# Optimization experiments

Measured on AMD Instinct MI355X. Metric: run time of the kernel, lower is better.

The kernel has to match this reference:

```python
"""Hybrid streaming-encoder residual layer (DEPTH layers, here 1).

Per layer (all mixers chunk-causal with CHUNK=64):
  x = x + 1/2 * SwiGLU_1(RMSNorm(x))                      (macaron half-step FFN)
  h = RMSNorm(x) @ W_in     -> columns partitioned into
        [u (512) | v (512) | c_q (256) | c_kv (128) | k_rope (32)]
  head group A: chunked spatial-gating MLP (gMLP), 4 channel groups x 128 ch,
        y_A = gelu(u) * (W_s[g] (masked 128x128) @ RMSNorm(gelu(v)) + b[g])
  head group B: multi-head latent attention (8 heads, q/kv low-rank latents,
        decoupled shared rotary key, per-head QK RMSNorm), block-causal chunk mask
  x = x + concat(RMSNorm(y_A), RMSNorm(y_B)) @ W_out
  x = x + 1/2 * SwiGLU_2(RMSNorm(x))                      (macaron half-step FFN)
  x = RMSNorm(x)                                          (block output norm)

Inputs:  x (BATCH, SEQ, D_MODEL) float32, positions (BATCH, SEQ) int32,
         per-layer parameters stacked along a leading DEPTH axis.
Output:  (BATCH, SEQ, D_MODEL).
"""
import jax, jax.numpy as jnp
from jax import lax

D_MODEL = 1024
BATCH = 16
SEQ = 4096
DEPTH = 1

CHUNK = 64
GMLP_BLOCK = 128
GMLP_GROUPS = 4
GMLP_GROUP_WIDTH = 128
GMLP_WIDTH = GMLP_GROUPS * GMLP_GROUP_WIDTH
MLA_HEADS = 8
QK_NOPE_DIM = 64
QK_ROPE_DIM = 32
QK_HEAD_DIM = QK_NOPE_DIM + QK_ROPE_DIM
V_HEAD_DIM = 64
Q_LORA_RANK = 256
KV_LORA_RANK = 128
MLA_WIDTH = MLA_HEADS * V_HEAD_DIM
MIX_WIDTH = GMLP_WIDTH + MLA_WIDTH
ROPE_THETA = 10000.0
Q_BLOCK = 128
IN_PROJ_OFFSETS = (512, 1024, 1280, 1408)
IN_PROJ_WIDTH = 1440
FFN_HIDDEN = 2816
RMS_EPS = 1e-6


def rmsnorm(x, g):
    xf = x.astype(jnp.float32)
    y = xf * lax.rsqrt(jnp.mean(xf * xf, axis=-1, keepdims=True) + RMS_EPS)
    return (y * g.astype(jnp.float32)).astype(x.dtype)


def swiglu(h, w_gate, w_up, w_down):
    return (jax.nn.silu(h @ w_gate) * (h @ w_up)) @ w_down


def rope_tables(positions):
    inv_freq = ROPE_THETA ** (-jnp.arange(0, QK_ROPE_DIM, 2, dtype=jnp.float32) / QK_ROPE_DIM)
    ang = positions.astype(jnp.float32)[..., None] * inv_freq
    return jnp.cos(ang)[:, :, None, :], jnp.sin(ang)[:, :, None, :]


def apply_rope(x, cos, sin):
    xf = x.astype(jnp.float32)
    half = QK_ROPE_DIM // 2
    x1, x2 = xf[..., :half], xf[..., half:]
    return jnp.concatenate([x1 * cos - x2 * sin, x2 * cos + x1 * sin], axis=-1).astype(x.dtype)


def gmlp_mixer(u, v, v_norm, w_s, b_s):
    B, S, _ = u.shape
    nb = S // GMLP_BLOCK
    u = jax.nn.gelu(u)
    v = rmsnorm(jax.nn.gelu(v).reshape(B, S, GMLP_GROUPS, GMLP_GROUP_WIDTH), v_norm)
    v = v.reshape(B, nb, GMLP_BLOCK, GMLP_GROUPS, GMLP_GROUP_WIDTH)
    pos = jnp.arange(GMLP_BLOCK)
    mask = (pos[None, :] // CHUNK) <= (pos[:, None] // CHUNK)
    w = jnp.where(mask[None], w_s, jnp.zeros_like(w_s))
    mixed = jnp.einsum('gij,bnjgc->bnigc', w, v) + b_s.T[None, None, :, :, None]
    return u * mixed.reshape(B, S, GMLP_WIDTH)


def block_causal_attention(q, k, v):
    B, S, H, Dq = q.shape
    nqb = S // Q_BLOCK
    q_blocks = (q * (Dq ** -0.5)).reshape(B, nqb, Q_BLOCK, H, Dq).transpose(1, 0, 2, 3, 4)
    k_chunk = jnp.arange(S) // CHUNK

    def one_block(args):
        qb, idx = args
        q_chunk = (idx * Q_BLOCK + jnp.arange(Q_BLOCK)) // CHUNK
        mask = k_chunk[None, :] <= q_chunk[:, None]
        s = jnp.einsum('bqhd,bkhd->bhqk', qb, k).astype(jnp.float32)
        s = jnp.where(mask[None, None], s, -1e30)
        p = jax.nn.softmax(s, axis=-1).astype(v.dtype)
        return jnp.einsum('bhqk,bkhd->bqhd', p, v)

    out = lax.map(one_block, (q_blocks, jnp.arange(nqb)))
    return out.transpose(1, 0, 2, 3, 4).reshape(B, S, H, v.shape[-1])


def mla_mixer(c_q, c_kv, k_rope, cos, sin, q_latent_norm, w_uq, kv_latent_norm, w_ukv,
              q_head_norm, k_head_norm):
    B, S, _ = c_q.shape
    q = (rmsnorm(c_q, q_latent_norm) @ w_uq).reshape(B, S, MLA_HEADS, QK_HEAD_DIM)
    kv = (rmsnorm(c_kv, kv_latent_norm) @ w_ukv).reshape(B, S, MLA_HEADS, QK_NOPE_DIM + V_HEAD_DIM)
    k_nope, v = kv[..., :QK_NOPE_DIM], kv[..., QK_NOPE_DIM:]
    k_r = jnp.broadcast_to(k_rope[:, :, None, :], (B, S, MLA_HEADS, QK_ROPE_DIM))
    k = jnp.concatenate([k_nope, k_r], axis=-1)
    q = rmsnorm(q, q_head_norm)
    k = rmsnorm(k, k_head_norm)
    q = jnp.concatenate([q[..., :QK_NOPE_DIM], apply_rope(q[..., QK_NOPE_DIM:], cos, sin)], axis=-1)
    k = jnp.concatenate([k[..., :QK_NOPE_DIM], apply_rope(k[..., QK_NOPE_DIM:], cos, sin)], axis=-1)
    out = block_causal_attention(q, k, v)
    return out.reshape(B, S, MLA_WIDTH)


def setup_inputs(seed: int = 0) -> dict:
    key = jax.random.key(seed)
    ks = jax.random.split(key, 32)
    f32 = jnp.float32

    def w(k, shape, fan_in):
        return jax.random.normal(k, shape, f32) * (fan_in ** -0.5)

    def gain(k, shape):
        return 1.0 + 0.01 * jax.random.normal(k, shape, f32)

    L = DEPTH
    x = jax.random.normal(ks[0], (BATCH, SEQ, D_MODEL), f32)
    offsets = jax.random.randint(ks[1], (BATCH, 1), 0, 64, dtype=jnp.int32) * CHUNK
    positions = (offsets + jnp.arange(SEQ, dtype=jnp.int32)[None, :]).astype(jnp.int32)
    return {
        "x": x,
        "positions": positions,
        "ffn1_norm": gain(ks[2], (L, D_MODEL)),
        "ffn1_w_gate": w(ks[3], (L, D_MODEL, FFN_HIDDEN), D_MODEL),
        "ffn1_w_up": w(ks[4], (L, D_MODEL, FFN_HIDDEN), D_MODEL),
        "ffn1_w_down": w(ks[5], (L, FFN_HIDDEN, D_MODEL), FFN_HIDDEN),
        "mix_norm": gain(ks[6], (L, D_MODEL)),
        "w_in": w(ks[7], (L, D_MODEL, IN_PROJ_WIDTH), D_MODEL),
        "gmlp_v_norm": gain(ks[8], (L, GMLP_GROUPS, GMLP_GROUP_WIDTH)),
        "gmlp_w_s": w(ks[9], (L, GMLP_GROUPS, GMLP_BLOCK, GMLP_BLOCK), GMLP_BLOCK),
        "gmlp_b_s": gain(ks[10], (L, GMLP_GROUPS, GMLP_BLOCK)),
        "q_latent_norm": gain(ks[11], (L, Q_LORA_RANK)),
        "w_uq": w(ks[12], (L, Q_LORA_RANK, MLA_HEADS * QK_HEAD_DIM), Q_LORA_RANK),
        "kv_latent_norm": gain(ks[13], (L, KV_LORA_RANK)),
        "w_ukv": w(ks[14], (L, KV_LORA_RANK, MLA_HEADS * (QK_NOPE_DIM + V_HEAD_DIM)), KV_LORA_RANK),
        "q_head_norm": gain(ks[15], (L, QK_HEAD_DIM)),
        "k_head_norm": gain(ks[16], (L, QK_HEAD_DIM)),
        "gmlp_out_norm": gain(ks[17], (L, GMLP_WIDTH)),
        "mla_out_norm": gain(ks[18], (L, MLA_WIDTH)),
        "w_out": w(ks[19], (L, MIX_WIDTH, D_MODEL), MIX_WIDTH),
        "ffn2_norm": gain(ks[20], (L, D_MODEL)),
        "ffn2_w_gate": w(ks[21], (L, D_MODEL, FFN_HIDDEN), D_MODEL),
        "ffn2_w_up": w(ks[22], (L, D_MODEL, FFN_HIDDEN), D_MODEL),
        "ffn2_w_down": w(ks[23], (L, FFN_HIDDEN, D_MODEL), FFN_HIDDEN),
        "final_norm": gain(ks[24], (L, D_MODEL)),
    }


def reference(x, positions, ffn1_norm, ffn1_w_gate, ffn1_w_up, ffn1_w_down, mix_norm, w_in,
              gmlp_v_norm, gmlp_w_s, gmlp_b_s, q_latent_norm, w_uq, kv_latent_norm, w_ukv,
              q_head_norm, k_head_norm, gmlp_out_norm, mla_out_norm, w_out,
              ffn2_norm, ffn2_w_gate, ffn2_w_up, ffn2_w_down, final_norm):
    cos, sin = rope_tables(positions)
    o1, o2, o3, o4 = IN_PROJ_OFFSETS
    for l in range(DEPTH):
        x = x + 0.5 * swiglu(rmsnorm(x, ffn1_norm[l]), ffn1_w_gate[l], ffn1_w_up[l], ffn1_w_down[l])
        h = rmsnorm(x, mix_norm[l]) @ w_in[l]
        u, v = h[..., :o1], h[..., o1:o2]
        c_q, c_kv, k_rope = h[..., o2:o3], h[..., o3:o4], h[..., o4:]
        y_a = gmlp_mixer(u, v, gmlp_v_norm[l], gmlp_w_s[l], gmlp_b_s[l])
        y_b = mla_mixer(c_q, c_kv, k_rope, cos, sin, q_latent_norm[l], w_uq[l],
                        kv_latent_norm[l], w_ukv[l], q_head_norm[l], k_head_norm[l])
        y = jnp.concatenate([rmsnorm(y_a, gmlp_out_norm[l]), rmsnorm(y_b, mla_out_norm[l])], axis=-1)
        x = x + y @ w_out[l]
        x = x + 0.5 * swiglu(rmsnorm(x, ffn2_norm[l]), ffn2_w_gate[l], ffn2_w_up[l], ffn2_w_down[l])
        x = rmsnorm(x, final_norm[l])
    return x
```

## Files before the change

kernel.hip:

```cpp
#include <hip/hip_runtime.h>
#include <hip/hip_cooperative_groups.h>
#include <cstdio>
#include <cstdint>
namespace cg = cooperative_groups;
#ifndef MK_COOP
#define MK_COOP 1
#endif
__device__ __forceinline__ int opaque_tid() { int t = threadIdx.x; asm volatile("" : "+v"(t)); return t; }
namespace pg8 {
#define PG8_LAS __attribute__((address_space(3)))
typedef unsigned short bf16_t;
typedef short bf16x8 __attribute__((ext_vector_type(8)));
typedef float f32x4 __attribute__((ext_vector_type(4)));
typedef unsigned u32x4 __attribute__((ext_vector_type(4)));
constexpr int BM = 256, BK = 64, HALF = 128, HTB = HALF * BK * 2  , STAGE_BYTES = 8 * HTB, NXCD = 8, WGM = 4;

__host__ __device__ __forceinline__ int lds_byte(int r, int c) { const int st = (r >> 4) * 2 + (c >> 5), rr = r & 15, cc = c & 31, ob = rr * 64 + cc * 2; return st * 1024 + (ob ^ (((ob >> 9) & 1) << 5)); }
__host__ __device__ __forceinline__ void stage_rc(int b, int& R, int& C) { const int st = b / 1024, sb = b % 1024, swz = sb ^ (((sb >> 9) & 1) << 5); R = (st >> 1) * 16 + swz / 64; C = (st & 1) * 32 + (swz % 64) / 2; }
__host__ __device__ __forceinline__ int perm32(int rho) { const int n = rho >> 4, i = rho & 15; return 8 * (i >> 2) + 4 * n + (i & 3); }

struct Unit { int pm, pn; };
struct Gemm { const bf16_t* A; const bf16_t* Bt; int M, N, K; };

struct StaticOrder {
// ... 127 lines not shown
#undef PG8_MMA
#undef PG8_WAIT_V
#undef PG8_WAIT_L
#undef PG8_BAR
#undef PG8_SCHED
}
}

#define LAS __attribute__((address_space(3)))
typedef unsigned short bf16_t;
typedef short bf16x8 __attribute__((ext_vector_type(8)));
typedef float f32x2 __attribute__((ext_vector_type(2)));
typedef float f32x4 __attribute__((ext_vector_type(4)));
typedef float f32x16 __attribute__((ext_vector_type(16)));
typedef unsigned u32x2 __attribute__((ext_vector_type(2)));
typedef unsigned u32x4 __attribute__((ext_vector_type(4)));


constexpr int M = 65536, SEQ = 4096, D = 1024, FF = 2816, NGU = 2 * FF, NINP = 1536, NIN = 1440;
constexpr float EPS = 1e-6f;
constexpr int LDS_BYTES = 135168;
constexpr size_t MiB = 1u << 20;
constexpr size_t WS_WGU1 = 0, WS_WD1 = 11 * MiB, WS_WGU2 = 17 * MiB, WS_WD2 = 28 * MiB, WS_WIN = 34 * MiB, WS_WOUT = 37 * MiB,
                 WS_WUQ = 39 * MiB, WS_WUKV = 40 * MiB, WS_WSM = 41 * MiB, WS_COS = 42 * MiB, WS_SIN = 46 * MiB;
constexpr size_t WS_BAR = 52 * MiB;
constexpr size_t WS_SS = 50 * MiB;
constexpr size_t WS_XN = 64 * MiB;
constexpr size_t WS_HID = 192 * MiB;
constexpr size_t WS_GU = 192 * MiB, WS_GV = 256 * MiB, WS_CQN = 448 * MiB, WS_CKVN = 480 * MiB, WS_KR = 496 * MiB;
constexpr size_t WS_QRAW = 544 * MiB, WS_KVRAW = 640 * MiB, WS_QF = 768 * MiB, WS_KF = 864 * MiB, WS_VT = 960 * MiB, WS_END = 1024 * MiB;
constexpr size_t WS_Y = WS_KVRAW;

struct Params { const float* in[25]; float* out; unsigned char* ws; int ph_lo, ph_hi; };

__device__ __forceinline__ unsigned cvt_pk(float lo, float hi) { unsigned r; asm volatile("v_cvt_pk_bf16_f32 %0, %1, %2" : "=v"(r) : "v"(lo), "v"(hi)); return r; }
__device__ __forceinline__ float bflo(unsigned w) { return __builtin_bit_cast(float, w << 16); }
__device__ __forceinline__ float bfhi(unsigned w) { return __builtin_bit_cast(float, w & 0xffff0000u); }
__device__ __forceinline__ float bf2f(bf16_t h) { return __builtin_bit_cast(float, (unsigned)h << 16); }
__device__ __forceinline__ float wave_sum(float v) {
#pragma unroll
    for (int o = 1; o < 64; o <<= 1) v += __shfl_xor(v, o);
    return v;
}
__device__ __forceinline__ float silu_f(float g) { return g * __builtin_amdgcn_rcpf(1.f + __builtin_amdgcn_exp2f(-1.4426950408889634f * g)); }
__device__ __forceinline__ float gelu_f(float x) {
    const float t = x * (1.f + 0.044715f * x * x);
    return x * __builtin_amdgcn_rcpf(1.f + __builtin_amdgcn_exp2f(-2.3022081986f * t));
}
__device__ __forceinline__ float sq4(f32x4 a) { return (a.x * a.x + a.y * a.y) + (a.z * a.z + a.w * a.w); }
__device__ __forceinline__ u32x4 pack8(f32x4 a, f32x4 b) { u32x4 o; o.x = cvt_pk(a.x, a.y); o.y = cvt_pk(a.z, a.w); o.z = cvt_pk(b.x, b.y); o.w = cvt_pk(b.z, b.w); return o; }


__device__ __forceinline__ float rstd_of(const float* SS, int row, float invw) { return 1.0f / sqrtf(SS[row] * invw + EPS); }
__device__ __forceinline__ void row_stat_add(float* SS, int row, float v, int fq) {
    v += __shfl_xor(v, 16); v += __shfl_xor(v, 32);
    if (fq == 0) unsafeAtomicAdd(SS + row, v);
}
template <bool SCALE> struct EpiSwiglu {
    static constexpr bool PERM = true, AFTER_DRAIN = false; static constexpr int MIDK = 0;
    bf16_t* H; const float* SS;
    __device__ __forceinline__ void operator()(const f32x4 (&acc)[2][2][4][2], const pg8::Unit& u, int wr, int wc, int fr, int fq) const {
        const int row0 = u.pm * 256 + wr * 64 + fr, col0 = u.pn * 128 + wc * 32 + 8 * fq;
        bf16_t* hb = H + (size_t)u.pm * 256 * FF + (size_t)(col0 >> 6) * (256 * 64) + (col0 & 63);
#pragma unroll
        for (int ai = 0; ai < 2; ++ai)
#pragma unroll
            for (int m = 0; m < 4; ++m) {
                const int row = row0 + ai * 128 + m * 16;
                const float r = SCALE ? rstd_of(SS, row, 1.f / 1024.f) : 1.f;
                const f32x4 g0 = acc[ai][0][m][0] * r, g1 = acc[ai][0][m][1] * r, u0 = acc[ai][1][m][0] * r, u1 = acc[ai][1][m][1] * r;
                f32x4 h0, h1;
                h0.x = silu_f(g0.x) * u0.x; h0.y = silu_f(g0.y) * u0.y; h0.z = silu_f(g0.z) * u0.z; h0.w = silu_f(g0.w) * u0.w;
                h1.x = silu_f(g1.x) * u1.x; h1.y = silu_f(g1.y) * u1.y; h1.z = silu_f(g1.z) * u1.z; h1.w = silu_f(g1.w) * u1.w;
                *(u32x4*)(hb + (wr * 64 + fr + ai * 128 + m * 16) * 64) = pack8(h0, h1);
            }
    }
};
template <bool RF32> struct EpiResid {
    static constexpr bool PERM = true, AFTER_DRAIN = false; static constexpr int MIDK = 0;
    const float* R; bf16_t* X; float* SS; float s;
    __device__ __forceinline__ void operator()(const f32x4 (&acc)[2][2][4][2], const pg8::Unit& u, int wr, int wc, int fr, int fq) const {
        const int row0 = u.pm * 256 + wr * 64 + fr, col0 = u.pn * 256 + wc * 32 + 8 * fq;
#pragma unroll
        for (int ai = 0; ai < 2; ++ai) {
            f32x4 r0[4][2], r1[4][2];
#pragma unroll
            for (int m = 0; m < 4; ++m)
#pragma unroll
                for (int bj = 0; bj < 2; ++bj) {
                    const size_t idx = (size_t)(row0 + ai * 128 + m * 16) * D + col0 + bj * 128;
                    if (RF32) { r0[m][bj] = *(const f32x4*)(R + idx); r1[m][bj] = *(const f32x4*)(R + idx + 4); }
                    else { const u32x4 w = *(const u32x4*)(X + idx); r0[m][bj] = (f32x4){bflo(w.x), bfhi(w.x), bflo(w.y), bfhi(w.y)}; r1[m][bj] = (f32x4){bflo(w.z), bfhi(w.z), bflo(w.w), bfhi(w.w)}; }
                }
            asm volatile("" ::: "memory");
#pragma unroll
            for (int m = 0; m < 4; ++m) {
                const int row = row0 + ai * 128 + m * 16; float ssq = 0.f;
#pragma unroll
                for (int bj = 0; bj < 2; ++bj) {
                    const size_t idx = (size_t)row * D + col0 + bj * 128;
                    const f32x4 v0 = r0[m][bj] + acc[ai][bj][m][0] * s, v1 = r1[m][bj] + acc[ai][bj][m][1] * s;
                    ssq += sq4(v0) + sq4(v1);
                    *(u32x4*)(X + idx) = pack8(v0, v1);
                }
                row_stat_add(SS, row, ssq, fq);
            }
        }
    }
};
struct EpiResidY {
    static constexpr bool PERM = true, AFTER_DRAIN = false; static constexpr int MIDK = 8;
    bf16_t* X; float* SS; const float* SSB; const LAS float* F;
    __device__ __forceinline__ void mid(f32x4 (&acc)[2][2][4][2], const pg8::Unit& u, int wr, int wc, int fr, int fq) const {
#pragma unroll
        for (int ai = 0; ai < 2; ++ai)
#pragma unroll
            for (int m = 0; m < 4; ++m) {
                const float f = F[wr * 64 + fr + ai * 128 + m * 16];
#pragma unroll
                for (int bj = 0; bj < 2; ++bj) { acc[ai][bj][m][0] = acc[ai][bj][m][0] * f; acc[ai][bj][m][1] = acc[ai][bj][m][1] * f; }
            }
    }
    __device__ __forceinline__ void operator()(const f32x4 (&acc)[2][2][4][2], const pg8::Unit& u, int wr, int wc, int fr, int fq) const {
        const int row0 = u.pm * 256 + wr * 64 + fr, col0 = u.pn * 256 + wc * 32 + 8 * fq;
#pragma unroll
        for (int ai = 0; ai < 2; ++ai) {
            u32x4 rw[4][2]; float rbv[4];
#pragma unroll
            for (int m = 0; m < 4; ++m) { rbv[m] = SSB[row0 + ai * 128 + m * 16];
#pragma unroll
                for (int bj = 0; bj < 2; ++bj) rw[m][bj] = *(const u32x4*)(X + (size_t)(row0 + ai * 128 + m * 16) * D + col0 + bj * 128); }
            asm volatile("" ::: "memory");
#pragma unroll
            for (int m = 0; m < 4; ++m) {
                const int row = row0 + ai * 128 + m * 16; float ssq = 0.f;
                const float rb = 1.0f / sqrtf(rbv[m] * (1.f / 512.f) + EPS);
#pragma unroll
                for (int bj = 0; bj < 2; ++bj) {
                    const size_t idx = (size_t)row * D + col0 + bj * 128;
                    const u32x4 w = rw[m][bj];
                    const f32x4 r0 = {bflo(w.x), bfhi(w.x), bflo(w.y), bfhi(w.y)}, r1 = {bflo(w.z), bfhi(w.z), bflo(w.w), bfhi(w.w)};
                    const f32x4 v0 = r0 + acc[ai][bj][m][0] * rb, v1 = r1 + acc[ai][bj][m][1] * rb;
                    ssq += sq4(v0) + sq4(v1);
                    *(u32x4*)(X + idx) = pack8(v0, v1);
                }
                row_stat_add(SS, row, ssq, fq);
            }
        }
    }
};
struct OrderY : pg8::StaticOrder {
    const float* SSA; const float* SSB; LAS float* F;
    __device__ __forceinline__ void a_ready(const pg8::Unit& u) const {
        const int t = threadIdx.x;
        if (t < 256) { const int row = u.pm * 256 + t; F[t] = sqrtf((SSB[row] * (1.f / 512.f) + EPS) / (SSA[row] * (1.f / 512.f) + EPS)); }
    }
};
struct EpiH {
    static constexpr bool PERM = true, AFTER_DRAIN = false; static constexpr int MIDK = 0;
    bf16_t* GU; bf16_t* GV; bf16_t* CQ; bf16_t* CKV; float* KR; const float* SS1; float* SSQ; float* SSKV;
    __device__ __forceinline__ void operator()(const f32x4 (&acc)[2][2][4][2], const pg8::Unit& u, int wr, int wc, int fr, int fq) const {
        const int row0 = u.pm * 256 + wr * 64 + fr, colw = wc * 32 + 8 * fq;
        if (u.pn < 4) {
            bf16_t* dst = (u.pn < 2 ? GU : GV) + (u.pn & 1) * 256 + colw;
#pragma unroll
            for (int ai = 0; ai < 2; ++ai)
#pragma unroll
                for (int m = 0; m < 4; ++m) {
                    const int row = row0 + ai * 128 + m * 16; const float r = rstd_of(SS1, row, 1.f / 1024.f);
#pragma unroll
                    for (int bj = 0; bj < 2; ++bj) {
                        const f32x4 a = acc[ai][bj][m][0] * r, b = acc[ai][bj][m][1] * r;
                        f32x4 ga, gb; ga.x = gelu_f(a.x); ga.y = gelu_f(a.y); ga.z = gelu_f(a.z); ga.w = gelu_f(a.w);
                        gb.x = gelu_f(b.x); gb.y = gelu_f(b.y); gb.z = gelu_f(b.z); gb.w = gelu_f(b.w);
                        *(u32x4*)(dst + (size_t)row * 512 + bj * 128) = pack8(ga, gb);
                    }
                }
        } else if (u.pn == 4) {
#pragma unroll
            for (int ai = 0; ai < 2; ++ai)
#pragma unroll
                for (int m = 0; m < 4; ++m) {
                    const int row = row0 + ai * 128 + m * 16; const float r = rstd_of(SS1, row, 1.f / 1024.f); float ssq = 0.f;
#pragma unroll
                    for (int bj = 0; bj < 2; ++bj) {
                        const f32x4 a = acc[ai][bj][m][0] * r, b = acc[ai][bj][m][1] * r; ssq += sq4(a) + sq4(b);
                        *(u32x4*)(CQ + (size_t)row * 256 + bj * 128 + colw) = pack8(a, b);
                    }
                    row_stat_add(SSQ, row, ssq, fq);
                }
        } else {
#pragma unroll
            for (int ai = 0; ai < 2; ++ai)
#pragma unroll
                for (int m = 0; m < 4; ++m) {
                    const int row = row0 + ai * 128 + m * 16; const float r = rstd_of(SS1, row, 1.f / 1024.f);
                    const f32x4 a = acc[ai][0][m][0] * r, b = acc[ai][0][m][1] * r;
                    *(u32x4*)(CKV + (size_t)row * 128 + colw) = pack8(a, b);
                    row_stat_add(SSKV, row, sq4(a) + sq4(b), fq);
                    if (wc == 0) { float* d = KR + (size_t)row * 32 + 8 * fq; *(f32x4*)d = acc[ai][1][m][0] * r; *(f32x4*)(d + 4) = acc[ai][1][m][1] * r; }
                }
        }
    }
};
struct EpiPlain {
    static constexpr bool PERM = true, AFTER_DRAIN = false; static constexpr int MIDK = 0;
    bf16_t* O; int ldc; const float* SS; float invw;
    __device__ __forceinline__ void operator()(const f32x4 (&acc)[2][2][4][2], const pg8::Unit& u, int wr, int wc, int fr, int fq) const {
        const int row0 = u.pm * 256 + wr * 64 + fr, col0 = u.pn * 256 + wc * 32 + 8 * fq;
#pragma unroll
        for (int ai = 0; ai < 2; ++ai)
#pragma unroll
            for (int m = 0; m < 4; ++m) {
                const int row = row0 + ai * 128 + m * 16; const float r = rstd_of(SS, row, invw);
#pragma unroll
                for (int bj = 0; bj < 2; ++bj)
                    *(u32x4*)(O + (size_t)row * ldc + col0 + bj * 128) = pack8(acc[ai][bj][m][0] * r, acc[ai][bj][m][1] * r);
            }
    }
};

__device__ __forceinline__ void tr_tile(const float* W, int ldw, const float* gain, bf16_t* dst, int dpitch, int mode, int tile, int nb, LAS float* scr, int lane) {
    const int kb = tile / nb, nbi = tile - kb * nb, k0 = kb * 64, n0 = nbi * 32;
    float wv[32];
#pragma unroll
    for (int i = 0; i < 32; ++i) wv[i] = W[(size_t)(k0 + 2 * i + (lane >> 5)) * ldw + n0 + (lane & 31)];
    if (gain) {
#pragma unroll
        for (int i = 0; i < 32; ++i) wv[i] *= gain[k0 + 2 * i + (lane >> 5)];
    }
#pragma unroll
// ... 33 lines not shown
    }
    LAS float* scr = (LAS float*)lds + wave * (64 * 33);
    constexpr int T_GU = 16 * 88, T_DN = 44 * 32, T_IN = 16 * 45, T_UQ = 4 * 24, T_UKV = 2 * 32, T_OUT = 8 * 32;
    constexpr int NT = 4 * T_GU + 2 * T_DN + T_IN + T_UQ + T_UKV + 2 * T_OUT;
    for (int it = gw; it < NT; it += NGW) {
        int r = it;
        if (r < T_GU) { tr_tile(p.in[3], FF, p.in[2], (bf16_t*)(ws + WS_WGU1), D, 1, r, 88, scr, lane); continue; } r -= T_GU;
        if (r < T_GU) { tr_tile(p.in[4], FF, p.in[2], (bf16_t*)(ws + WS_WGU1), D, 2, r, 88, scr, lane); continue; } r -= T_GU;
        if (r < T_GU) { tr_tile(p.in[21], FF, p.in[20], (bf16_t*)(ws + WS_WGU2), D, 1, r, 88, scr, lane); continue; } r -= T_GU;
        if (r < T_GU) { tr_tile(p.in[22], FF, p.in[20], (bf16_t*)(ws + WS_WGU2), D, 2, r, 88, scr, lane); continue; } r -= T_GU;
        if (r < T_DN) { tr_tile(p.in[5], D, nullptr, (bf16_t*)(ws + WS_WD1), FF, 0, r, 32, scr, lane); continue; } r -= T_DN;
        if (r < T_DN) { tr_tile(p.in[23], D, nullptr, (bf16_t*)(ws + WS_WD2), FF, 0, r, 32, scr, lane); continue; } r -= T_DN;
        if (r < T_IN) { tr_tile(p.in[7], NIN, p.in[6], (bf16_t*)(ws + WS_WIN), D, 0, r, 45, scr, lane); continue; } r -= T_IN;
        if (r < T_UQ) { tr_tile(p.in[12], 768, p.in[11], (bf16_t*)(ws + WS_WUQ), 256, 0, r, 24, scr, lane); continue; } r -= T_UQ;
        if (r < T_UKV) { tr_tile(p.in[14], 1024, p.in[13], (bf16_t*)(ws + WS_WUKV), 128, 0, r, 32, scr, lane); continue; } r -= T_UKV;
        if (r < T_OUT) { tr_tile(p.in[19], D, p.in[17], (bf16_t*)(ws + WS_WOUT), D, 0, r, 32, scr, lane); continue; } r -= T_OUT;
        tr_tile(p.in[19] + (size_t)512 * D, D, p.in[18], (bf16_t*)(ws + WS_WOUT) + 512, D, 0, r, 32, scr, lane);
    }
    const int gt = blockIdx.x * 512 + tid, NGT = G * 512;
    { f32x4* z = (f32x4*)(ws + WS_SS); const f32x4 zero = {0.f, 0.f, 0.f, 0.f};
      for (int i = gt; i < 7 * M / 4; i += NGT) z[i] = zero; }
    { u32x4* z = (u32x4*)((bf16_t*)(ws + WS_WIN) + (size_t)NIN * D); const u32x4 zero = {0u, 0u, 0u, 0u};
      for (int i = gt; i < (NINP - NIN) * D / 8; i += NGT) z[i] = zero; }
    { bf16_t* wsm = (bf16_t*)(ws + WS_WSM);
      for (int i = gt; i < 4 * 128 * 128 / 2; i += NGT) { const int e = 2 * i, ii = (e >> 7) & 127, jj = e & 127;
          const f32x2 v = *(const f32x2*)(p.in[9] + e); const bool keep = (jj >> 6) <= (ii >> 6);
          *(unsigned*)(wsm + e) = keep ? cvt_pk(v.x, v.y) : 0u; } }
    { float* ct = (float*)(ws + WS_COS); float* st = (float*)(ws + WS_SIN); const int* pos = (const int*)p.in[1];
      for (int i = gt; i < M * 16; i += NGT) { const int f = i & 15;
          const float inv = exp2f(-(float)f * (13.287712379549449f / 16.f));
          const float ang = (float)pos[i >> 4] * inv;
          double rev = (double)ang * 0.15915494309189535; rev -= rint(rev);
          const float rr = (float)(rev * 6.283185307179586);
          ct[i] = cosf(rr); st[i] = sinf(rr); } }
}

__device__ __forceinline__ void ynorm_phase(bf16_t* Y, int G) {
    const int tid_ = opaque_tid(), lane = tid_ & 63, gw = blockIdx.x * 8 + (tid_ >> 6), NGW = G * 8;
    for (int m = gw; m < M; m += 4 * NGW) {
        u32x4 a[4], b[4];
#pragma unroll
        for (int k = 0; k < 4; ++k) { const int mm = (m + k * NGW < M) ? m + k * NGW : m; const bf16_t* y = Y + (size_t)mm * 1024;
            a[k] = *(const u32x4*)(y + 8 * lane); b[k] = *(const u32x4*)(y + 512 + 8 * lane); }
#pragma unroll
        for (int k = 0; k < 4; ++k) { const int mm = m + k * NGW; if (mm < M) {
            bf16_t* y = Y + (size_t)mm * 1024;
            const f32x4 a0 = {bflo(a[k].x), bfhi(a[k].x), bflo(a[k].y), bfhi(a[k].y)}, a1 = {bflo(a[k].z), bfhi(a[k].z), bflo(a[k].w), bfhi(a[k].w)};
            const f32x4 b0 = {bflo(b[k].x), bfhi(b[k].x), bflo(b[k].y), bfhi(b[k].y)}, b1 = {bflo(b[k].z), bfhi(b[k].z), bflo(b[k].w), bfhi(b[k].w)};
            const float sa = wave_sum(sq4(a0) + sq4(a1)), sb = wave_sum(sq4(b0) + sq4(b1));
            const float ra = 1.0f / sqrtf(sa * (1.f / 512.f) + EPS), rb = 1.0f / sqrtf(sb * (1.f / 512.f) + EPS);
            *(u32x4*)(y + 8 * lane) = pack8(a0 * ra, a1 * ra); *(u32x4*)(y + 512 + 8 * lane) = pack8(b0 * rb, b1 * rb); } }
    }
}
__device__ __forceinline__ void final_phase(const bf16_t* X, const float* SS, const float* gain, float* out, int G) {
    const int tid_ = opaque_tid(), lane = tid_ & 63, gw = blockIdx.x * 8 + (tid_ >> 6), NGW = G * 8;
    const f32x4* g4 = (const f32x4*)gain;
    const f32x4 ga0 = g4[2 * lane], ga1 = g4[2 * lane + 1], gb0 = g4[128 + 2 * lane], gb1 = g4[129 + 2 * lane];
    for (int m = gw; m < M; m += 4 * NGW) {
        u32x4 a[4], b[4]; float sv[4];
#pragma unroll
        for (int k = 0; k < 4; ++k) { const int mm = (m + k * NGW < M) ? m + k * NGW : m; const bf16_t* x = X + (size_t)mm * D;
            a[k] = *(const u32x4*)(x + 8 * lane); b[k] = *(const u32x4*)(x + 512 + 8 * lane); sv[k] = SS[mm]; }
#pragma unroll
        for (int k = 0; k < 4; ++k) { const int mm = m + k * NGW; if (mm < M) {
            f32x4* o4 = (f32x4*)(out + (size_t)mm * D);
            const float r = 1.0f / sqrtf(sv[k] * (1.f / 1024.f) + EPS);
            const f32x4 a0 = {bflo(a[k].x), bfhi(a[k].x), bflo(a[k].y), bfhi(a[k].y)}, a1 = {bflo(a[k].z), bfhi(a[k].z), bflo(a[k].w), bfhi(a[k].w)};
            const f32x4 b0 = {bflo(b[k].x), bfhi(b[k].x), bflo(b[k].y), bfhi(b[k].y)}, b1 = {bflo(b[k].z), bfhi(b[k].z), bflo(b[k].w), bfhi(b[k].w)};
            o4[2 * lane] = a0 * r * ga0; o4[2 * lane + 1] = a1 * r * ga1; o4[128 + 2 * lane] = b0 * r * gb0; o4[129 + 2 * lane] = b1 * r * gb1; } }
    }
}

constexpr float QSCALE = 0.10206207261596577f * 1.4426950408889634f;
__device__ __forceinline__ void finalize_phase(const Params& p, LAS unsigned char* lds, int G) {
    unsigned char* ws = p.ws;
    const int tid = opaque_tid(), lane = tid & 63, wave = tid >> 6, gw = blockIdx.x * 8 + wave, NGW = G * 8;
    const bf16_t* QRAW = (const bf16_t*)(ws + WS_QRAW); const bf16_t* KVRAW = (const bf16_t*)(ws + WS_KVRAW); const float* KR = (const float*)(ws + WS_KR);
    const float* COS = (const float*)(ws + WS_COS); const float* SIN = (const float*)(ws + WS_SIN);
    bf16_t* KF = (bf16_t*)(ws + WS_KF); bf16_t* VT = (bf16_t*)(ws + WS_VT);
    const int h = lane >> 3, sub = lane & 7;
    const float* gq = p.in[15]; const float* gk = p.in[16];
    const f32x4 gqa = *(const f32x4*)(gq + 8 * sub), gqb = *(const f32x4*)(gq + 8 * sub + 4); const f32x2 gq1 = *(const f32x2*)(gq + 64 + 2 * sub), gq2 = *(const f32x2*)(gq + 80 + 2 * sub);
    const f32x4 gka = *(const f32x4*)(gk + 8 * sub), gkb = *(const f32x4*)(gk + 8 * sub + 4); const f32x2 gk1 = *(const f32x2*)(gk + 64 + 2 * sub), gk2 = *(const f32x2*)(gk + 80 + 2 * sub);
    for (int rowb = gw; rowb < M; rowb += 4 * NGW) {
        u32x4 kn8[4]; f32x2 kx1[4], kx2[4], csv[4], snv[4];
#pragma unroll
        for (int k = 0; k < 4; ++k) {
            const int row = (rowb + k * NGW < M) ? rowb + k * NGW : rowb;
            const bf16_t* kk = KVRAW + (size_t)row * 1024 + h * 128;
            kn8[k] = *(const u32x4*)(kk + 8 * sub);
            kx1[k] = *(const f32x2*)(KR + (size_t)row * 32 + 2 * sub); kx2[k] = *(const f32x2*)(KR + (size_t)row * 32 + 16 + 2 * sub);
            csv[k] = *(const f32x2*)(COS + (size_t)row * 16 + 2 * sub); snv[k] = *(const f32x2*)(SIN + (size_t)row * 16 + 2 * sub);
        }
#pragma unroll
        for (int k = 0; k < 4; ++k) {
            const int row = rowb + k * NGW;
            if (row < M) {
                const int b = row >> 12, s = row & 4095;
                const f32x2 cs = csv[k], sn = snv[k];
                const size_t orow = ((size_t)(b * 8 + h) * SEQ + s) * 96;
                {
                    const u32x4 n8 = kn8[k];
                    f32x4 a0 = {bflo(n8.x), bfhi(n8.x), bflo(n8.y), bfhi(n8.y)}, a1 = {bflo(n8.z), bfhi(n8.z), bflo(n8.w), bfhi(n8.w)};
                    f32x2 x1 = kx1[k], x2 = kx2[k];
                    float ss = sq4(a0) + sq4(a1) + (x1.x * x1.x + x1.y * x1.y) + (x2.x * x2.x + x2.y * x2.y);
                    ss += __shfl_xor(ss, 1); ss += __shfl_xor(ss, 2); ss += __shfl_xor(ss, 4);
                    const float r = 1.0f / sqrtf(ss * (1.f / 96.f) + EPS);
                    a0 = a0 * gka * r; a1 = a1 * gkb * r; x1 = x1 * gk1 * r; x2 = x2 * gk2 * r;
                    const f32x2 o1 = x1 * cs - x2 * sn, o2 = x2 * cs + x1 * sn;
                    *(u32x4*)(KF + orow + 8 * sub) = pack8(a0, a1);
                    *(unsigned*)(KF + orow + 64 + 2 * sub) = cvt_pk(o1.x, o1.y); *(unsigned*)(KF + orow + 80 + 2 * sub) = cvt_pk(o2.x, o2.y);
                }
            }
        }
    }
    LAS bf16_t* buf = (LAS bf16_t*)lds;
    for (int t = blockIdx.x; t < M / 64; t += G) {
        const int row0 = t * 64;
#pragma unroll
        for (int i = 0; i < 8; ++i) { const int pc = tid + 512 * i, tok = pc >> 6, c = pc & 63;
            const u32x4 v = *(const u32x4*)(KVRAW + (size_t)(row0 + tok) * 1024 + (c >> 3) * 128 + 64 + (c & 7) * 8);
            *(LAS u32x4*)(buf + tok * 520 + c * 8) = v; }
        __syncthreads();
        const int b = row0 >> 12, s0 = row0 & 4095;
        bf16_t* dst = VT + ((size_t)(b * 8) * 64 + tid) * SEQ + s0;
#pragma unroll
        for (int i = 0; i < 8; ++i) {
            u32x4 o;
            o.x = (unsigned)buf[(8 * i + 0) * 520 + tid] | ((unsigned)buf[(8 * i + 1) * 520 + tid] << 16);
            o.y = (unsigned)buf[(8 * i + 2) * 520 + tid] | ((unsigned)buf[(8 * i + 3) * 520 + tid] << 16);
            o.z = (unsigned)buf[(8 * i + 4) * 520 + tid] | ((unsigned)buf[(8 * i + 5) * 520 + tid] << 16);
            o.w = (unsigned)buf[(8 * i + 6) * 520 + tid] | ((unsigned)buf[(8 * i + 7) * 520 + tid] << 16);
            *(u32x4*)(dst + 8 * i) = o;
        }
        __syncthreads();
    }
}

__device__ __forceinline__ void gmlp_phase(const Params& p, LAS unsigned char* lds, int G) {
    unsigned char* ws = p.ws;
    const int tid = opaque_tid(), lane = tid & 63, wave = tid >> 6, l32 = lane & 31, hi = lane >> 5, wi = wave >> 1, wc = wave & 1;
    const bf16_t* GU = (const bf16_t*)(ws + WS_GU); const bf16_t* GV = (const bf16_t*)(ws + WS_GV); const bf16_t* WSM = (const bf16_t*)(ws + WS_WSM);
    bf16_t* Y = (bf16_t*)(ws + WS_Y);
    const float* gvn = p.in[8]; const float* bs = p.in[10];
    float* SSA = (float*)(ws + WS_SS) + 5 * M;
    LAS bf16_t* vT = (LAS bf16_t*)lds;
    const int j = tid >> 2, part = tid & 3;
    const int nunits = M / 128;
    if ((int)blockIdx.x >= nunits) return;
    u32x4 v0, v1, v2, v3;
    { const u32x4* src = (const u32x4*)(GV + (size_t)(blockIdx.x * 128 + j) * 512 + part * 32); v0 = src[0]; v1 = src[1]; v2 = src[2]; v3 = src[3]; }
    for (int unit = blockIdx.x; unit < nunits; unit += G) {
        const int row0 = unit * 128;
        for (int g = 0; g < 4; ++g) {
            const int i = 32 * wi + l32; const size_t tok = (size_t)(row0 + i);
            const int cb = g * 128 + 64 * wc + 4 * hi;
            const bf16_t* ap = WSM + (size_t)(g * 128 + i) * 128 + 8 * hi;
            bf16x8 wf[8]; u32x2 guv[8];
#pragma unroll
            for (int ks = 0; ks < 8; ++ks) wf[ks] = *(const bf16x8*)(ap + 16 * ks);
#pragma unroll
            for (int q = 0; q < 4; ++q) { guv[2 * q] = *(const u32x2*)(GU + tok * 512 + cb + 8 * q); guv[2 * q + 1] = *(const u32x2*)(GU + tok * 512 + cb + 32 + 8 * q); }
            const float bi = bs[g * 128 + i];
            {
                float f[32];
                f[0] = bflo(v0.x); f[1] = bfhi(v0.x); f[2] = bflo(v0.y); f[3] = bfhi(v0.y); f[4] = bflo(v0.z); f[5] = bfhi(v0.z); f[6] = bflo(v0.w); f[7] = bfhi(v0.w);
                f[8] = bflo(v1.x); f[9] = bfhi(v1.x); f[10] = bflo(v1.y); f[11] = bfhi(v1.y); f[12] = bflo(v1.z); f[13] = bfhi(v1.z); f[14] = bflo(v1.w); f[15] = bfhi(v1.w);
                f[16] = bflo(v2.x); f[17] = bfhi(v2.x); f[18] = bflo(v2.y); f[19] = bfhi(v2.y); f[20] = bflo(v2.z); f[21] = bfhi(v2.z); f[22] = bflo(v2.w); f[23] = bfhi(v2.w);
                f[24] = bflo(v3.x); f[25] = bfhi(v3.x); f[26] = bflo(v3.y); f[27] = bfhi(v3.y); f[28] = bflo(v3.z); f[29] = bfhi(v3.z); f[30] = bflo(v3.w); f[31] = bfhi(v3.w);
                float ss = 0.f;
#pragma unroll
                for (int e = 0; e < 32; ++e) ss += f[e] * f[e];
                ss += __shfl_xor(ss, 1); ss += __shfl_xor(ss, 2);
                const float r = 1.0f / sqrtf(ss * (1.f / 128.f) + EPS);
#pragma unroll
                for (int e = 0; e < 32; e += 2) { const unsigned w = cvt_pk(f[e] * r, f[e + 1] * r);
                    vT[(part * 32 + e) * 136 + j] = (bf16_t)(w & 0xffffu); vT[(part * 32 + e + 1) * 136 + j] = (bf16_t)(w >> 16); }
            }
            {
                const int gn = (g + 1) & 3, un = (g == 3) ? unit + G : unit;
                if (un < nunits) { const u32x4* src = (const u32x4*)(GV + (size_t)(un * 128 + j) * 512 + gn * 128 + part * 32); v0 = src[0]; v1 = src[1]; v2 = src[2]; v3 = src[3]; }
            }
            __syncthreads();
            f32x16 acc0, acc1;
#pragma unroll
            for (int e = 0; e < 16; ++e) { acc0[e] = 0.f; acc1[e] = 0.f; }
            const LAS bf16_t* bp0 = vT + (64 * wc + l32) * 136 + 8 * hi; const LAS bf16_t* bp1 = bp0 + 32 * 136;
#pragma unroll
            for (int ks = 0; ks < 8; ++ks) {
                const bf16x8 b0 = *(const LAS bf16x8*)(bp0 + 16 * ks), b1 = *(const LAS bf16x8*)(bp1 + 16 * ks);
                acc0 = __builtin_amdgcn_mfma_f32_32x32x16_bf16(b0, wf[ks], acc0, 0, 0, 0);
                acc1 = __builtin_amdgcn_mfma_f32_32x32x16_bf16(b1, wf[ks], acc1, 0, 0, 0);
            }
            float yss = 0.f;
#pragma unroll
            for (int q = 0; q < 4; ++q) {
#pragma unroll
                for (int hb = 0; hb < 2; ++hb) {
                    const int c = cb + 32 * hb + 8 * q;
                    const u32x2 gu = guv[2 * q + hb]; const f32x4 gv = *(const f32x4*)(gvn + c);
                    const float a0 = hb ? acc1[4 * q] : acc0[4 * q], a1 = hb ? acc1[4 * q + 1] : acc0[4 * q + 1], a2 = hb ? acc1[4 * q + 2] : acc0[4 * q + 2], a3 = hb ? acc1[4 * q + 3] : acc0[4 * q + 3];
                    const float y0 = bflo(gu.x) * (gv.x * a0 + bi), y1 = bfhi(gu.x) * (gv.y * a1 + bi), y2 = bflo(gu.y) * (gv.z * a2 + bi), y3 = bfhi(gu.y) * (gv.w * a3 + bi);
                    yss += (y0 * y0 + y1 * y1) + (y2 * y2 + y3 * y3);
                    u32x2 o; o.x = cvt_pk(y0, y1); o.y = cvt_pk(y2, y3);
                    *(u32x2*)(Y + tok * 1024 + c) = o;
                }
// ... 320 lines not shown
```

Baseline: 3.369 ms.

## Prefetch V-transpose tiles, deepen K-prep batching, and interleave residual epilogue loads

The V-transpose loop now prefetches the next tile's KV data into registers while the current tile is transposed through LDS. This overlaps global loads with LDS work. The K-normalization/rope loop now batches 8 rows of loads per iteration instead of 4, giving more memory-level parallelism at the cost of more registers. The residual epilogues drop their up-front batched loads in favour of per-element loads, which lowers register pressure but may expose more load latency.

Result: no change. 3.325 ms (median of 2 runs) (-1.3%).

```diff
diff --git a/kernel.hip b/kernel.hip
--- a/kernel.hip
+++ b/kernel.hip
@@ -233,30 +233,22 @@
     __device__ __forceinline__ void operator()(const f32x4 (&acc)[2][2][4][2], const pg8::Unit& u, int wr, int wc, int fr, int fq) const {
         const int row0 = u.pm * 256 + wr * 64 + fr, col0 = u.pn * 256 + wc * 32 + 8 * fq;
 #pragma unroll
-        for (int ai = 0; ai < 2; ++ai) {
-            f32x4 r0[4][2], r1[4][2];
-#pragma unroll
-            for (int m = 0; m < 4; ++m)
-#pragma unroll
-                for (int bj = 0; bj < 2; ++bj) {
-                    const size_t idx = (size_t)(row0 + ai * 128 + m * 16) * D + col0 + bj * 128;
-                    if (RF32) { r0[m][bj] = *(const f32x4*)(R + idx); r1[m][bj] = *(const f32x4*)(R + idx + 4); }
-                    else { const u32x4 w = *(const u32x4*)(X + idx); r0[m][bj] = (f32x4){bflo(w.x), bfhi(w.x), bflo(w.y), bfhi(w.y)}; r1[m][bj] = (f32x4){bflo(w.z), bfhi(w.z), bflo(w.w), bfhi(w.w)}; }
-                }
-            asm volatile("" ::: "memory");
+        for (int ai = 0; ai < 2; ++ai)
 #pragma unroll
             for (int m = 0; m < 4; ++m) {
                 const int row = row0 + ai * 128 + m * 16; float ssq = 0.f;
 #pragma unroll
                 for (int bj = 0; bj < 2; ++bj) {
                     const size_t idx = (size_t)row * D + col0 + bj * 128;
-                    const f32x4 v0 = r0[m][bj] + acc[ai][bj][m][0] * s, v1 = r1[m][bj] + acc[ai][bj][m][1] * s;
+                    f32x4 r0, r1;
+                    if (RF32) { r0 = *(const f32x4*)(R + idx); r1 = *(const f32x4*)(R + idx + 4); }
+                    else { const u32x4 w = *(const u32x4*)(X + idx); r0 = (f32x4){bflo(w.x), bfhi(w.x), bflo(w.y), bfhi(w.y)}; r1 = (f32x4){bflo(w.z), bfhi(w.z), bflo(w.w), bfhi(w.w)}; }
+                    const f32x4 v0 = r0 + acc[ai][bj][m][0] * s, v1 = r1 + acc[ai][bj][m][1] * s;
                     ssq += sq4(v0) + sq4(v1);
                     *(u32x4*)(X + idx) = pack8(v0, v1);
                 }
                 row_stat_add(SS, row, ssq, fq);
             }
-        }
     }
 };
 struct EpiResidY {
@@ -275,21 +267,15 @@
     __device__ __forceinline__ void operator()(const f32x4 (&acc)[2][2][4][2], const pg8::Unit& u, int wr, int wc, int fr, int fq) const {
         const int row0 = u.pm * 256 + wr * 64 + fr, col0 = u.pn * 256 + wc * 32 + 8 * fq;
 #pragma unroll
-        for (int ai = 0; ai < 2; ++ai) {
-            u32x4 rw[4][2]; float rbv[4];
-#pragma unroll
-            for (int m = 0; m < 4; ++m) { rbv[m] = SSB[row0 + ai * 128 + m * 16];
-#pragma unroll
-                for (int bj = 0; bj < 2; ++bj) rw[m][bj] = *(const u32x4*)(X + (size_t)(row0 + ai * 128 + m * 16) * D + col0 + bj * 128); }
-            asm volatile("" ::: "memory");
+        for (int ai = 0; ai < 2; ++ai)
 #pragma unroll
             for (int m = 0; m < 4; ++m) {
                 const int row = row0 + ai * 128 + m * 16; float ssq = 0.f;
-                const float rb = 1.0f / sqrtf(rbv[m] * (1.f / 512.f) + EPS);
+                const float rb = rstd_of(SSB, row, 1.f / 512.f);
 #pragma unroll
                 for (int bj = 0; bj < 2; ++bj) {
                     const size_t idx = (size_t)row * D + col0 + bj * 128;
-                    const u32x4 w = rw[m][bj];
+                    const u32x4 w = *(const u32x4*)(X + idx);
                     const f32x4 r0 = {bflo(w.x), bfhi(w.x), bflo(w.y), bfhi(w.y)}, r1 = {bflo(w.z), bfhi(w.z), bflo(w.w), bfhi(w.w)};
                     const f32x4 v0 = r0 + acc[ai][bj][m][0] * rb, v1 = r1 + acc[ai][bj][m][1] * rb;
                     ssq += sq4(v0) + sq4(v1);
@@ -297,7 +283,6 @@
                 }
                 row_stat_add(SS, row, ssq, fq);
             }
-        }
     }
 };
 struct OrderY : pg8::StaticOrder {
@@ -497,10 +482,10 @@
     const float* gq = p.in[15]; const float* gk = p.in[16];
     const f32x4 gqa = *(const f32x4*)(gq + 8 * sub), gqb = *(const f32x4*)(gq + 8 * sub + 4); const f32x2 gq1 = *(const f32x2*)(gq + 64 + 2 * sub), gq2 = *(const f32x2*)(gq + 80 + 2 * sub);
     const f32x4 gka = *(const f32x4*)(gk + 8 * sub), gkb = *(const f32x4*)(gk + 8 * sub + 4); const f32x2 gk1 = *(const f32x2*)(gk + 64 + 2 * sub), gk2 = *(const f32x2*)(gk + 80 + 2 * sub);
-    for (int rowb = gw; rowb < M; rowb += 4 * NGW) {
-        u32x4 kn8[4]; f32x2 kx1[4], kx2[4], csv[4], snv[4];
-#pragma unroll
-        for (int k = 0; k < 4; ++k) {
+    for (int rowb = gw; rowb < M; rowb += 8 * NGW) {
+        u32x4 kn8[8]; f32x2 kx1[8], kx2[8], csv[8], snv[8];
+#pragma unroll
+        for (int k = 0; k < 8; ++k) {
             const int row = (rowb + k * NGW < M) ? rowb + k * NGW : rowb;
             const bf16_t* kk = KVRAW + (size_t)row * 1024 + h * 128;
             kn8[k] = *(const u32x4*)(kk + 8 * sub);
@@ -508,7 +493,7 @@
             csv[k] = *(const f32x2*)(COS + (size_t)row * 16 + 2 * sub); snv[k] = *(const f32x2*)(SIN + (size_t)row * 16 + 2 * sub);
         }
 #pragma unroll
-        for (int k = 0; k < 4; ++k) {
+        for (int k = 0; k < 8; ++k) {
             const int row = rowb + k * NGW;
             if (row < M) {
                 const int b = row >> 12, s = row & 4095;
@@ -530,13 +515,22 @@
         }
     }
     LAS bf16_t* buf = (LAS bf16_t*)lds;
+    u32x4 vp[8];
+    if ((int)blockIdx.x < M / 64) {
+#pragma unroll
+        for (int i = 0; i < 8; ++i) { const int pc = tid + 512 * i, tok = pc >> 6, c = pc & 63;
+            vp[i] = *(const u32x4*)(KVRAW + (size_t)(blockIdx.x * 64 + tok) * 1024 + (c >> 3) * 128 + 64 + (c & 7) * 8); }
+    }
     for (int t = blockIdx.x; t < M / 64; t += G) {
         const int row0 = t * 64;
 #pragma unroll
-        for (int i = 0; i < 8; ++i) { const int pc = tid + 512 * i, tok = pc >> 6, c = pc & 63;
-            const u32x4 v = *(const u32x4*)(KVRAW + (size_t)(row0 + tok) * 1024 + (c >> 3) * 128 + 64 + (c & 7) * 8);
-            *(LAS u32x4*)(buf + tok * 520 + c * 8) = v; }
+        for (int i = 0; i < 8; ++i) { const int pc = tid + 512 * i, tok = pc >> 6, c = pc & 63; *(LAS u32x4*)(buf + tok * 520 + c * 8) = vp[i]; }
         __syncthreads();
+        if (t + G < M / 64) {
+#pragma unroll
+            for (int i = 0; i < 8; ++i) { const int pc = tid + 512 * i, tok = pc >> 6, c = pc & 63;
+                vp[i] = *(const u32x4*)(KVRAW + (size_t)((t + G) * 64 + tok) * 1024 + (c >> 3) * 128 + 64 + (c & 7) * 8); }
+        }
         const int b = row0 >> 12, s0 = row0 & 4095;
         bf16_t* dst = VT + ((size_t)(b * 8) * 64 + tid) * SEQ + s0;
 #pragma unroll
```
